# Performance work log

Measured on AMD Instinct MI355X. Metric: run time of the kernel, lower is better.

The kernel has to match this reference:

```python
"""Hybrid parallel-branch decoder layer (Griffin-style gated merge of two causal token mixers).

Per layer:
  h = RMSNorm(x)
  [q | k | v | u | g_attn | g_pool] = h @ w_in          (one combined input projection)
  branch A: MoBA block-sparse causal attention (QK-norm, partial rotary on first quarter of head dims)
  branch B: multi-scale causal pooling mixer (windows 2/4/8/16 per channel group, minus token,
            per-group linear, per-channel scale)
  m = sigmoid(g_attn) * (A @ w_up_attn) + sigmoid(g_pool) * (B @ w_up_pool)
  x = x + m @ w_out
  x = x + relu(RMSNorm(x) @ w_ff1)^2 @ w_ff2

Input  x: (BATCH, SEQ, D_MODEL) float32.
Output  : (BATCH, SEQ, D_MODEL).
"""
import jax, jax.numpy as jnp
from jax import lax

D_MODEL = 1024
BATCH = 8
SEQ = 2048
DEPTH = 1

ATTN_HEADS = 8
HEAD_DIM = 64
ATTN_WIDTH = ATTN_HEADS * HEAD_DIM
MOBA_BLOCK = 256
MOBA_TOPK = 3
ROPE_THETA = 500000.0
ROPE_DIM = HEAD_DIM // 4
QUERY_CHUNK = 16
POOL_WINDOWS = (2, 4, 8, 16)
POOL_GROUPS = len(POOL_WINDOWS)
POOL_GROUP_WIDTH = 128
POOL_WIDTH = POOL_GROUPS * POOL_GROUP_WIDTH
D_FF = 4 * D_MODEL
IN_WIDTH = 3 * ATTN_WIDTH + POOL_WIDTH + 2 * D_MODEL
RMS_EPS = 1e-6


def rms_norm(x, g):
    xf = x.astype(jnp.float32)
    y = xf * lax.rsqrt(jnp.mean(xf * xf, axis=-1, keepdims=True) + RMS_EPS)
    return (y * g.astype(jnp.float32)).astype(x.dtype)


def partial_rope(x, pos):
    half = ROPE_DIM // 2
    inv_freq = ROPE_THETA ** (-jnp.arange(half, dtype=jnp.float32) / half)
    ang = pos.astype(jnp.float32)[:, None] * inv_freq[None, :]
    cos = jnp.cos(ang)[None, :, None, :]
    sin = jnp.sin(ang)[None, :, None, :]
    xr = x[..., :ROPE_DIM].astype(jnp.float32)
    x1, x2 = xr[..., :half], xr[..., half:]
    rot = jnp.concatenate([x1 * cos - x2 * sin, x2 * cos + x1 * sin], axis=-1)
    return jnp.concatenate([rot.astype(x.dtype), x[..., ROPE_DIM:]], axis=-1)


def moba_attention(q, k, v):
    B, H, S, Dh = q.shape
    nb = -(-S // MOBA_BLOCK)
    pad = nb * MOBA_BLOCK - S
    kb = jnp.pad(k, ((0, 0), (0, 0), (0, pad), (0, 0))).reshape(B, H, nb, MOBA_BLOCK, Dh)
    vb = jnp.pad(v, ((0, 0), (0, 0), (0, pad), (0, 0))).reshape(B, H, nb, MOBA_BLOCK, Dh)
    counts = jnp.clip(S - jnp.arange(nb) * MOBA_BLOCK, 1, MOBA_BLOCK).astype(jnp.float32)
    k_mean = jnp.sum(kb.astype(jnp.float32), axis=3) / counts[:, None]
    gate = jnp.einsum('bhsd,bhnd->bhsn', q.astype(jnp.float32), k_mean)
    q_blk = jnp.arange(S) // MOBA_BLOCK
    fully_past = jnp.arange(nb)[None, :] < q_blk[:, None]
    gate = jnp.where(fully_past, gate, -jnp.inf)
    n_sel = min(MOBA_TOPK, nb)
    _, top_idx = lax.top_k(gate, n_sel)
    top_ok = top_idx < q_blk[:, None]

    scale = Dh ** -0.5
    n_chunks = S // QUERY_CHUNK
    bi = jnp.arange(B)[:, None, None, None]
    hi = jnp.arange(H)[None, :, None, None]

    def chunk(c):
        s0 = c * QUERY_CHUNK
        qc = lax.dynamic_slice_in_dim(q, s0, QUERY_CHUNK, axis=2)
        idx = lax.dynamic_slice_in_dim(top_idx, s0, QUERY_CHUNK, axis=2)
        ok = lax.dynamic_slice_in_dim(top_ok, s0, QUERY_CHUNK, axis=2)
        blk = s0 // MOBA_BLOCK
        k_own = lax.dynamic_index_in_dim(kb, blk, axis=2, keepdims=False)
        v_own = lax.dynamic_index_in_dim(vb, blk, axis=2, keepdims=False)
        k_sel = kb[bi, hi, idx]
        v_sel = vb[bi, hi, idx]
        s_own = jnp.einsum('bhqd,bhkd->bhqk', qc, k_own,
                           preferred_element_type=jnp.float32) * scale
        qpos = s0 + jnp.arange(QUERY_CHUNK)
        kpos = blk * MOBA_BLOCK + jnp.arange(MOBA_BLOCK)
        s_own = jnp.where(kpos[None, :] <= qpos[:, None], s_own, -jnp.inf)
        s_sel = jnp.einsum('bhqd,bhqnkd->bhqnk', qc, k_sel,
                           preferred_element_type=jnp.float32) * scale
        s_sel = jnp.where(ok[..., None], s_sel, -jnp.inf)
        s_sel = s_sel.reshape(B, H, QUERY_CHUNK, n_sel * MOBA_BLOCK)
        p = jax.nn.softmax(jnp.concatenate([s_own, s_sel], axis=-1), axis=-1).astype(v.dtype)
        p_own = p[..., :MOBA_BLOCK]
        p_sel = p[..., MOBA_BLOCK:].reshape(B, H, QUERY_CHUNK, n_sel, MOBA_BLOCK)
        o = (jnp.einsum('bhqk,bhkd->bhqd', p_own, v_own, preferred_element_type=jnp.float32)
             + jnp.einsum('bhqnk,bhqnkd->bhqd', p_sel, v_sel, preferred_element_type=jnp.float32))
        return o.astype(q.dtype)

    out = lax.map(chunk, jnp.arange(n_chunks))
    return out.transpose(1, 2, 0, 3, 4).reshape(B, H, S, Dh)


def multiscale_pool(u, w_grp, chan_scale):
    B, S, _ = u.shape
    uf = u.astype(jnp.float32).reshape(B, S, POOL_GROUPS, POOL_GROUP_WIDTH)
    csum = jnp.cumsum(uf, axis=1)
    t = jnp.arange(S)
    pooled = []
    for g, w in enumerate(POOL_WINDOWS):
        c = csum[:, :, g]
        c_lag = jnp.pad(c[:, :S - w], ((0, 0), (w, 0), (0, 0)))
        cnt = jnp.minimum(t + 1, w).astype(jnp.float32)
        pooled.append((c - c_lag) / cnt[None, :, None])
    pooled = jnp.stack(pooled, axis=2) - uf
    y = jnp.einsum('bsgc,gcd->bsgd', pooled, w_grp.astype(jnp.float32))
    y = y.reshape(B, S, POOL_WIDTH) * chan_scale.astype(jnp.float32)
    return y.astype(u.dtype)


def setup_inputs(seed: int = 0) -> dict:
    key = jax.random.key(seed)
    ks = jax.random.split(key, 14)
    f32 = jnp.float32

    def nrm(k, shape, fan_in):
        return jax.random.normal(k, shape, f32) * (fan_in ** -0.5)

    x = jax.random.normal(ks[0], (BATCH, SEQ, D_MODEL), f32)
    norm_mix = 1.0 + 0.02 * jax.random.normal(ks[1], (DEPTH, D_MODEL), f32)
    w_in = nrm(ks[2], (DEPTH, D_MODEL, IN_WIDTH), D_MODEL)
    q_norm = 1.0 + 0.02 * jax.random.normal(ks[3], (DEPTH, HEAD_DIM), f32)
    k_norm = 1.0 + 0.02 * jax.random.normal(ks[4], (DEPTH, HEAD_DIM), f32)
    w_pool_grp = nrm(ks[5], (DEPTH, POOL_GROUPS, POOL_GROUP_WIDTH, POOL_GROUP_WIDTH), POOL_GROUP_WIDTH)
    pool_scale = 1.0 + 0.02 * jax.random.normal(ks[6], (DEPTH, POOL_WIDTH), f32)
    w_up_attn = nrm(ks[7], (DEPTH, ATTN_WIDTH, D_MODEL), ATTN_WIDTH)
    w_up_pool = nrm(ks[8], (DEPTH, POOL_WIDTH, D_MODEL), POOL_WIDTH)
    w_out = nrm(ks[9], (DEPTH, D_MODEL, D_MODEL), D_MODEL)
    norm_mlp = 1.0 + 0.02 * jax.random.normal(ks[10], (DEPTH, D_MODEL), f32)
    w_ff1 = nrm(ks[11], (DEPTH, D_MODEL, D_FF), D_MODEL)
    w_ff2 = nrm(ks[12], (DEPTH, D_FF, D_MODEL), D_FF)
    return {"x": x, "norm_mix": norm_mix, "w_in": w_in, "q_norm": q_norm, "k_norm": k_norm,
            "w_pool_grp": w_pool_grp, "pool_scale": pool_scale, "w_up_attn": w_up_attn,
            "w_up_pool": w_up_pool, "w_out": w_out, "norm_mlp": norm_mlp,
            "w_ff1": w_ff1, "w_ff2": w_ff2}


def reference(x, norm_mix, w_in, q_norm, k_norm, w_pool_grp, pool_scale, w_up_attn,
              w_up_pool, w_out, norm_mlp, w_ff1, w_ff2):
    B, S, _ = x.shape
    pos = jnp.arange(S)
    splits = [ATTN_WIDTH, 2 * ATTN_WIDTH, 3 * ATTN_WIDTH,
              3 * ATTN_WIDTH + POOL_WIDTH, 3 * ATTN_WIDTH + POOL_WIDTH + D_MODEL]
    for l in range(DEPTH):
        h = rms_norm(x, norm_mix[l])
        proj = h @ w_in[l]
        q, k, v, u, g_a, g_p = jnp.split(proj, splits, axis=-1)
        q = partial_rope(rms_norm(q.reshape(B, S, ATTN_HEADS, HEAD_DIM), q_norm[l]), pos)
        k = partial_rope(rms_norm(k.reshape(B, S, ATTN_HEADS, HEAD_DIM), k_norm[l]), pos)
        v = v.reshape(B, S, ATTN_HEADS, HEAD_DIM)
        o_attn = moba_attention(q.transpose(0, 2, 1, 3), k.transpose(0, 2, 1, 3),
                                v.transpose(0, 2, 1, 3))
        o_attn = o_attn.transpose(0, 2, 1, 3).reshape(B, S, ATTN_WIDTH)
        o_pool = multiscale_pool(u, w_pool_grp[l], pool_scale[l])
        gate_a = jax.nn.sigmoid(g_a.astype(jnp.float32))
        gate_p = jax.nn.sigmoid(g_p.astype(jnp.float32))
        merged = (gate_a * (o_attn @ w_up_attn[l]).astype(jnp.float32)
                  + gate_p * (o_pool @ w_up_pool[l]).astype(jnp.float32)).astype(x.dtype)
        x = x + merged @ w_out[l]
        h2 = rms_norm(x, norm_mlp[l])
        x = x + jnp.square(jax.nn.relu(h2 @ w_ff1[l])) @ w_ff2[l]
    return x
```

## Files before the change

kernel.hip:

```cpp
#include <hip/hip_runtime.h>
#include <hip/hip_cooperative_groups.h>
#include <cstdio>
#include <cstdint>
namespace cg = cooperative_groups;
#ifndef MK_N_LAUNCHES
#define MK_N_LAUNCHES 1
#endif
namespace pg8 {
#define PG8_LAS __attribute__((address_space(3)))
typedef unsigned short bf16_t;
typedef short bf16x8 __attribute__((ext_vector_type(8)));
typedef float f32x4 __attribute__((ext_vector_type(4)));
typedef unsigned u32x4 __attribute__((ext_vector_type(4)));
constexpr int BM = 256, BK = 64, HALF = 128, HTB = HALF * BK * 2  , STAGE_BYTES = 8 * HTB, NXCD = 8, WGM = 8;

__host__ __device__ __forceinline__ int lds_byte(int r, int c) { const int st = (r >> 4) * 2 + (c >> 5), rr = r & 15, cc = c & 31, ob = rr * 64 + cc * 2; return st * 1024 + (ob ^ (((ob >> 9) & 1) << 5)); }
__host__ __device__ __forceinline__ void stage_rc(int b, int& R, int& C) { const int st = b / 1024, sb = b % 1024, swz = sb ^ (((sb >> 9) & 1) << 5); R = (st >> 1) * 16 + swz / 64; C = (st & 1) * 32 + (swz % 64) / 2; }
__host__ __device__ __forceinline__ int perm32(int rho) { const int n = rho >> 4, i = rho & 15; return 8 * (i >> 2) + 4 * n + (i & 3); }

struct Unit { int pm, pn, part; };
struct Gemm { const bf16_t* A0; const bf16_t* A1; const bf16_t* B0; const bf16_t* B1; int M, N, K; };

struct StaticOrder {
    int nM, nN, nwg, G, c;
// ... 3 lines not shown
        int wgid = (int)L; { const int q = nwg / NXCD, r = nwg % NXCD, xcd = wgid % NXCD, off = wgid / NXCD; wgid = (xcd < r ? xcd * (q + 1) : r * (q + 1) + (xcd - r) * q) + off; }
        const int nig = WGM * nN, gid = wgid / nig, fm = gid * WGM, gsz = (nM - fm) < WGM ? (nM - fm) : WGM;
        u.pm = fm + ((wgid % nig) % gsz); u.pn = (wgid % nig) / gsz; u.part = 0; return true;
    }
};
struct DualOrder {
    StaticOrder s;
    __host__ __device__ bool next(int i, Unit& u) const { if (!s.next(i >> 1, u)) return false; u.part = i & 1; return true; }
};

__device__ __forceinline__ unsigned cvt_pk_bf16(float lo, float hi) { unsigned r; asm volatile("v_cvt_pk_bf16_f32 %0, %1, %2" : "=v"(r) : "v"(lo), "v"(hi)); return r; }
__device__ __forceinline__ u32x4 pack8(const f32x4& a, const f32x4& b) { u32x4 w; w.x = cvt_pk_bf16(a[0], a[1]); w.y = cvt_pk_bf16(a[2], a[3]); w.z = cvt_pk_bf16(b[0], b[1]); w.w = cvt_pk_bf16(b[2], b[3]); return w; }
__device__ __forceinline__ void unpack8(const u32x4& w, f32x4& a, f32x4& b) {
    a[0] = __uint_as_float(w.x << 16); a[1] = __uint_as_float(w.x & 0xffff0000u); a[2] = __uint_as_float(w.y << 16); a[3] = __uint_as_float(w.y & 0xffff0000u);
    b[0] = __uint_as_float(w.z << 16); b[1] = __uint_as_float(w.z & 0xffff0000u); b[2] = __uint_as_float(w.w << 16); b[3] = __uint_as_float(w.w & 0xffff0000u); }
__device__ __forceinline__ float sigm(float x) { return __builtin_amdgcn_rcpf(1.0f + __expf(-x)); }

constexpr float QSCALE = 0.125f * 1.4426950408889634f;
constexpr float RMS_EPS = 1e-6f;

struct EpiProj {
    static constexpr bool DUAL = false;
    bf16_t* base;     const float *qn, *kn, *rope; float* kmsum;
    __device__ __forceinline__ void operator()(f32x4 (&acc)[2][2][4][2], const Unit& u, int wr, int wc, int fr, int fq) const {
        const int pn = u.pn, row0 = u.pm * BM + wr * 64 + fr;
        if (pn < 4) {
            const bool isk = pn >= 2; const float* nw = isk ? kn : qn; bf16_t* O = base + (size_t)(pn >> 1) * (8u << 20); const float osc = isk ? 1.0f : QSCALE;
            const int head = (pn & 1) * 4 + wc;
            f32x4 w[2][2], ks[2][2];
#pragma unroll
            for (int bj = 0; bj < 2; ++bj)
#pragma unroll
                for (int n = 0; n < 2; ++n) { w[bj][n] = *(const f32x4*)(nw + 32 * bj + 8 * fq + 4 * n); ks[bj][n] = (f32x4){0.f, 0.f, 0.f, 0.f}; }
#pragma unroll
            for (int ai = 0; ai < 2; ++ai)
#pragma unroll
                for (int m = 0; m < 4; ++m) {
                    const int row = row0 + ai * HALF + m * 16, pos = row & 2047;
                    float ss = 0.f;
#pragma unroll
                    for (int bj = 0; bj < 2; ++bj)
#pragma unroll
                        for (int n = 0; n < 2; ++n) { const f32x4 v = acc[ai][bj][m][n]; ss += (v[0] * v[0] + v[1] * v[1]) + (v[2] * v[2] + v[3] * v[3]); }
                    ss += __shfl_xor(ss, 16); ss += __shfl_xor(ss, 32);
                    const float rinv = __builtin_amdgcn_rsqf(ss * (1.0f / 64.0f) + RMS_EPS);
                    f32x4 y[2][2];
#pragma unroll
                    for (int bj = 0; bj < 2; ++bj)
#pragma unroll
                        for (int n = 0; n < 2; ++n) y[bj][n] = acc[ai][bj][m][n] * rinv * w[bj][n];
                    const float* rp = rope + pos * 16;
#pragma unroll
                    for (int n = 0; n < 2; ++n) {
                        const f32x4 c = *(const f32x4*)(rp + 4 * n), s = *(const f32x4*)(rp + 8 + 4 * n); f32x4 p;
#pragma unroll
                        for (int j = 0; j < 4; ++j) p[j] = __shfl_xor(y[0][n][j], 16);
                        const f32x4 r0 = y[0][n] * c - p * s, r1 = y[0][n] * c + p * s;
                        if (fq == 0) y[0][n] = r0; else if (fq == 1) y[0][n] = r1;
                    }
                    if (isk) {
#pragma unroll
                        for (int bj = 0; bj < 2; ++bj)
#pragma unroll
                            for (int n = 0; n < 2; ++n) ks[bj][n] += y[bj][n];
                    }
                    bf16_t* rowp = O + (size_t)row * 512 + head * 64 + 8 * fq;
#pragma unroll
                    for (int bj = 0; bj < 2; ++bj) *(u32x4*)(rowp + 32 * bj) = pack8(y[bj][0] * osc, y[bj][1] * osc);
                }
            if (isk) {
                float* kp = kmsum + ((size_t)u.pm * 8 + head) * 64 + 8 * fq;
#pragma unroll
                for (int bj = 0; bj < 2; ++bj)
#pragma unroll
                    for (int n = 0; n < 2; ++n)
#pragma unroll
                        for (int j = 0; j < 4; ++j) {
                            float v = ks[bj][n][j];
                            v += __shfl_xor(v, 1); v += __shfl_xor(v, 2); v += __shfl_xor(v, 4); v += __shfl_xor(v, 8);
                            if (fr == 0) atomicAdd(kp + 32 * bj + 4 * n + j, v);
                        }
            }
        } else {
            const bool sg = pn >= 8;
            bf16_t* O = sg ? base + (size_t)(32u << 20) + (size_t)((pn - 8) >> 2) * (16u << 20) : base + (size_t)(pn >> 1) * (8u << 20);
            const int ldc = sg ? 1024 : 512, cb = sg ? ((pn - 8) & 3) * 256 : (pn & 1) * 256;
            const int col0 = cb + wc * 64 + 8 * fq;
#pragma unroll
            for (int ai = 0; ai < 2; ++ai)
#pragma unroll
                for (int m = 0; m < 4; ++m) {
                    bf16_t* rowp = O + (size_t)(row0 + ai * HALF + m * 16) * ldc + col0;
#pragma unroll
                    for (int bj = 0; bj < 2; ++bj) {
                        f32x4 v0 = acc[ai][bj][m][0], v1 = acc[ai][bj][m][1];
                        if (sg) {
#pragma unroll
                            for (int j = 0; j < 4; ++j) { v0[j] = sigm(v0[j]); v1[j] = sigm(v1[j]); }
                        }
                        *(u32x4*)(rowp + 32 * bj) = pack8(v0, v1);
                    }
                }
        }
    }
};

struct EpiMerge {
    static constexpr bool DUAL = true;
    const bf16_t *GA, *GP; bf16_t* MG;
    __device__ __forceinline__ void operator()(f32x4 (&acc)[2][2][4][2], const Unit& u, int wr, int wc, int fr, int fq) const {
        const int row0 = u.pm * BM + wr * 64 + fr, col0 = u.pn * BM + wc * 64 + 8 * fq;
#pragma unroll
        for (int ai = 0; ai < 2; ++ai)
#pragma unroll
            for (int m = 0; m < 4; ++m) {
                const size_t off = (size_t)(row0 + ai * HALF + m * 16) * 1024 + col0;
#pragma unroll
                for (int bj = 0; bj < 2; ++bj) {
                    f32x4 p0, p1; unpack8(*(const u32x4*)(GP + off + 32 * bj), p0, p1);
                    if (u.part == 0) {
                        f32x4 a0, a1; unpack8(*(const u32x4*)(GA + off + 32 * bj), a0, a1);
#pragma unroll
                        for (int j = 0; j < 4; ++j) { acc[ai][bj][m][0][j] *= a0[j] * __builtin_amdgcn_rcpf(p0[j]); acc[ai][bj][m][1][j] *= a1[j] * __builtin_amdgcn_rcpf(p1[j]); }
                    } else {
                        *(u32x4*)(MG + off + 32 * bj) = pack8(acc[ai][bj][m][0] * p0, acc[ai][bj][m][1] * p1);
                    }
                }
            }
    }
};

struct EpiX1 {
    static constexpr bool DUAL = false;
    const float* x; bf16_t* X1; float* rowss;
    __device__ __forceinline__ void operator()(f32x4 (&acc)[2][2][4][2], const Unit& u, int wr, int wc, int fr, int fq) const {
        const int row0 = u.pm * BM + wr * 64 + fr, col0 = u.pn * BM + wc * 64 + 8 * fq;
#pragma unroll
        for (int ai = 0; ai < 2; ++ai)
#pragma unroll
            for (int m = 0; m < 4; ++m) {
                const int row = row0 + ai * HALF + m * 16; const size_t off = (size_t)row * 1024 + col0; float ss = 0.f;
#pragma unroll
                for (int bj = 0; bj < 2; ++bj) {
                    const f32x4 v0 = *(const f32x4*)(x + off + 32 * bj) + acc[ai][bj][m][0], v1 = *(const f32x4*)(x + off + 32 * bj + 4) + acc[ai][bj][m][1];
                    ss += (v0[0] * v0[0] + v0[1] * v0[1]) + (v0[2] * v0[2] + v0[3] * v0[3]) + (v1[0] * v1[0] + v1[1] * v1[1]) + (v1[2] * v1[2] + v1[3] * v1[3]);
                    *(u32x4*)(X1 + off + 32 * bj) = pack8(v0, v1);
                }
                ss += __shfl_xor(ss, 16); ss += __shfl_xor(ss, 32);
                if (fq == 0) atomicAdd(rowss + row, ss);
            }
    }
};

struct EpiRelu2 {
    static constexpr bool DUAL = false;
    const float* rowss; bf16_t* H;
    __device__ __forceinline__ void operator()(f32x4 (&acc)[2][2][4][2], const Unit& u, int wr, int wc, int fr, int fq) const {
        const int row0 = u.pm * BM + wr * 64 + fr, col0 = u.pn * BM + wc * 64 + 8 * fq;
#pragma unroll
        for (int ai = 0; ai < 2; ++ai)
#pragma unroll
            for (int m = 0; m < 4; ++m) {
                const int row = row0 + ai * HALF + m * 16; const float rstd = __builtin_amdgcn_rsqf(rowss[row] * (1.0f / 1024.0f) + RMS_EPS);
                bf16_t* rowp = H + (size_t)row * 4096 + col0;
#pragma unroll
                for (int bj = 0; bj < 2; ++bj) {
                    f32x4 v0 = acc[ai][bj][m][0] * rstd, v1 = acc[ai][bj][m][1] * rstd;
#pragma unroll
                    for (int j = 0; j < 4; ++j) { const float a = fmaxf(v0[j], 0.f), b = fmaxf(v1[j], 0.f); v0[j] = a * a; v1[j] = b * b; }
                    *(u32x4*)(rowp + 32 * bj) = pack8(v0, v1);
                }
            }
    }
};

struct EpiOut {
    static constexpr bool DUAL = false;
    const bf16_t* X1; float* out;
    __device__ __forceinline__ void operator()(f32x4 (&acc)[2][2][4][2], const Unit& u, int wr, int wc, int fr, int fq) const {
        const int row0 = u.pm * BM + wr * 64 + fr, col0 = u.pn * BM + wc * 64 + 8 * fq;
#pragma unroll
        for (int ai = 0; ai < 2; ++ai)
#pragma unroll
            for (int m = 0; m < 4; ++m) {
                const size_t off = (size_t)(row0 + ai * HALF + m * 16) * 1024 + col0;
#pragma unroll
                for (int bj = 0; bj < 2; ++bj) {
                    f32x4 a, b; unpack8(*(const u32x4*)(X1 + off + 32 * bj), a, b);
                    *(f32x4*)(out + off + 32 * bj) = a + acc[ai][bj][m][0]; *(f32x4*)(out + off + 32 * bj + 4) = b + acc[ai][bj][m][1];
                }
            }
    }
};

template <class Epi, class Sched, bool ALIGN_EPI = false, bool SP2 = false>
__device__ __forceinline__ void gemm_phase(PG8_LAS unsigned char* lds, const Gemm g, const Sched& S, const Epi& E) {
    const int tid = threadIdx.x, wid = __builtin_amdgcn_readfirstlane(tid >> 6), lane = tid & 63, wr = wid >> 2, wc = wid & 3, fr = lane & 15, fq = lane >> 4;
    const int K = g.K, nt = K / BK;
    unsigned voffA[2], voffB[2];
#pragma unroll
    for (int i = 0; i < 2; ++i) { int R, C; stage_rc(tid * 16 + i * 8192, R, C); const int Rb = 64 * (R >> 5) + perm32(R & 31);
        voffA[i] = (unsigned)(R * K + C) * 2u; voffB[i] = (unsigned)(Rb * K + C) * 2u; }
    const size_t kstep = (size_t)(BK * 2);
    const size_t hstep = (size_t)HALF * K * 2; const size_t hstepB = (size_t)32 * K * 2;
    const size_t tstep = 2 * hstep;
    const unsigned ldsw = (unsigned)wid * 1024u;
    const int aoff = lds_byte(wr * 64 + fr, fq * 8), boff = lds_byte(wc * 32 + fr, fq * 8);
#define PG8_SA(b, h) (((b) * 2 + (h)) * HTB)
#define PG8_SB(b, h) ((4 + (b) * 2 + (h)) * HTB)
// ... 314 lines not shown
  { float sacc=pB0[0]+pB0[1]; _Pragma("unroll") for(int r=2;r<16;++r)sacc+=pB0[r]; _Pragma("unroll") for(int r=0;r<16;++r)sacc+=pB1[r]; l_reg+=sacc;
    pw0=(u32x4){PKW(pB0,0),PKW(pB0,2),PKW(pB0,4),PKW(pB0,6)};pw1=(u32x4){PKW(pB0,8),PKW(pB0,10),PKW(pB0,12),PKW(pB0,14)};pw2=(u32x4){PKW(pB1,0),PKW(pB1,2),PKW(pB1,4),PKW(pB1,6)};pw3=(u32x4){PKW(pB1,8),PKW(pB1,10),PKW(pB1,12),PKW(pB1,14)};
    SBAR(); pv(o,vb0+sl_cur,PAF(0),PAF(1),PAF(2),PAF(3)); }
  #undef PKW
  #undef PAF
  #undef VFR
  #undef PIN
  #undef MX3
  #undef GAPA
  #undef GAPB
  #undef EX
  #undef VRD
  #undef KRD
  #undef STEP
  #undef ENDW
  {auto rr=__builtin_amdgcn_permlane32_swap(__float_as_uint(l_reg),__float_as_uint(l_reg),false,false);l_reg=__uint_as_float(rr[0])+__uint_as_float(rr[1]);}
  if(hi==0)wsf[32+r32]=l_reg;asm volatile("s_waitcnt lgkmcnt(0)":::"memory");
  float rli[16];
  #pragma unroll
  for(int r=0;r<16;++r)rli[r]=__builtin_amdgcn_rcpf(wsf[32+crow(r,hi)]);
  bf16*Ow=O+(rowbase+q0+wid*QBLK)*DM+h*D;
  { bf16*stg=(bf16*)(shm+LDS_OST)+wid*2048;
    #pragma unroll
    for(int r=0;r<16;++r){const int orow=crow(r,hi);
      #pragma unroll
      for(int d0=0;d0<2;++d0)stg[orow*64+d0*32+r32]=__float2bfloat16(o[d0][r]*rli[r]);}
    asm volatile("s_waitcnt lgkmcnt(0)":::"memory");
    #pragma unroll
    for(int i=0;i<4;++i){const int row=i*8+(lane>>3),ch=lane&7; const u32x4 v=*(const u32x4*)(stg+row*64+ch*8); ATTN_STORE16(Ow+(long)row*DM+ch*8,v);} }
  asm volatile("s_waitcnt lgkmcnt(0)\n\ts_barrier":::"memory");
  #undef TM
  #undef DMA_K
  #undef DMA_V
  #undef CMASK
  #undef START
  #undef RESC
  #undef ROT
}
constexpr int ATTN_LDS_BYTES=LDS_BYTES;
struct AttnTensors { const bf16* Q; const bf16* K; const bf16* V; bf16* O; const float* kmsum; };
struct AttnUnit { int bh; int qb; };
struct StaticOrder {
  int vcu;
  __device__ __forceinline__ explicit StaticOrder(int grid,int block):vcu((block%8)*(grid/8)+block/8){}
  __device__ __forceinline__ bool next(int i,AttnUnit&u)const{ if(i>=2)return false; const int s=vcu&3; u.bh=vcu>>2; u.qb=(i==0)?7-s:s; return true; }
};
template<class Sched,int THRL=8> __device__ __forceinline__ void attn_phase(char*lds,const AttnTensors&T,const Sched&S){
  AttnUnit u;
  for(int i=0;S.next(i,u);++i){ attn_unit<THRL>(u.bh/NHEAD,u.bh%NHEAD,u.qb,T.Q,T.K,T.V,T.O,T.kmsum,lds); }
}
#undef SBAR
#undef WAIT_BAR
}
constexpr int NWAVES = 8;
constexpr int N_LAUNCHES = MK_N_LAUNCHES;
constexpr int PER_PHASE = 7;
constexpr int BATCH = 8, SEQ = 2048, D = 1024, H = 8, HD = 64, AW = 512, PW = 512, FF = 4096, INW = 4096;
constexpr int M = BATCH * SEQ;
constexpr size_t MiB = 1u << 20;
constexpr size_t WS_CTL = 0, CTL_ZERO_BYTES = 1 * MiB;
constexpr size_t WS_KMSUM = 0, WS_ROWSS = 256 * 1024, WS_BAR = 512 * 1024;
constexpr size_t WS_WIN = 1 * MiB, WS_W1 = 9 * MiB, WS_W2 = 17 * MiB, WS_WOUT = 25 * MiB, WS_WUA = 27 * MiB, WS_WUP = 28 * MiB;
constexpr size_t WS_ROPE = 29 * MiB;
constexpr size_t WS_XN = 32 * MiB;
constexpr size_t WS_Q = 64 * MiB, WS_K = 80 * MiB, WS_V = 96 * MiB, WS_U = 112 * MiB, WS_GA = 128 * MiB, WS_GP = 160 * MiB;
constexpr size_t WS_H = 64 * MiB;
static_assert(WS_K - WS_Q == 16 * MiB && WS_V - WS_Q == 32 * MiB && WS_U - WS_Q == 48 * MiB && WS_GA - WS_Q == 64 * MiB && WS_GP - WS_GA == 32 * MiB, "EpiProj address arithmetic");
constexpr size_t WS_OA = 192 * MiB, WS_PL = 208 * MiB, WS_MG = 224 * MiB, WS_END = 256 * MiB;
constexpr int RING_BYTES = 131072, LDS_BYTES = 147456;

#define GAS __attribute__((address_space(1)))
#define LAS __attribute__((address_space(3)))
typedef unsigned short bf16;
typedef unsigned v4u __attribute__((ext_vector_type(4)));
typedef float f32x4 __attribute__((ext_vector_type(4)));
#define LDS_WAIT() asm volatile("s_waitcnt lgkmcnt(0)" ::: "memory")
__device__ __forceinline__ unsigned f2bf(float f) { unsigned u = __builtin_bit_cast(unsigned, f); return (u + 0x7fffu + ((u >> 16) & 1u)) >> 16; }
__device__ __forceinline__ unsigned pk2(float lo, float hi) { return f2bf(lo) | (f2bf(hi) << 16); }
__device__ __forceinline__ float wave_sum(float v) {
#pragma unroll
    for (int o = 1; o < 64; o <<= 1) v += __shfl_xor(v, o);
    return v;
}
__device__ __forceinline__ void p0_transpose_item(const float* W, int K, int N, bf16* WT, LAS float* scr, int item, int lane, const float* kscale = nullptr) {
    const int nblk = N / 32, kb = item / nblk, nb = item % nblk, k0 = 64 * kb, n0 = 32 * nb;
#pragma unroll 8
    for (int i = 0; i < 32; ++i) { const int kk = 2 * i + (lane >> 5); scr[kk * 33 + (lane & 31)] = W[(size_t)(k0 + kk) * N + n0 + (lane & 31)] * (kscale ? kscale[k0 + kk] : 1.0f); }
    LDS_WAIT(); asm volatile("" ::: "memory");
    const int c = lane & 7;
#pragma unroll
    for (int j = 0; j < 4; ++j) { const int n = (lane >> 3) + 8 * j; const LAS float* s = scr + (8 * c) * 33 + n;
        v4u o; o.x = pk2(s[0 * 33], s[1 * 33]); o.y = pk2(s[2 * 33], s[3 * 33]); o.z = pk2(s[4 * 33], s[5 * 33]); o.w = pk2(s[6 * 33], s[7 * 33]);
        *(GAS v4u*)(WT + (size_t)(n0 + n) * K + k0 + 8 * c) = o; }
    LDS_WAIT(); asm volatile("" ::: "memory");
}

#define RLX_AGENT __ATOMIC_RELAXED, __HIP_MEMORY_SCOPE_AGENT
#define XB_TMO      128
#define XB_XCNT(j)  (256  + 64 * (j))
#define XB_XSUB(j)  (1280 + 64 * (j))
#define XB_XGEN(j)  (2304 + 64 * (j))
#define XB_TOP      3328
#define XB_TOPGEN   3392
#define XCD_BAR_WORDS 3456
#define XB_SPIN_CAP (1u << 18)

__device__ __forceinline__ unsigned xb_ld(unsigned* p)              { return __hip_atomic_load(p, __ATOMIC_RELAXED, __HIP_MEMORY_SCOPE_AGENT); }
__device__ __forceinline__ unsigned xb_add(unsigned* p, unsigned v) { return __hip_atomic_fetch_add(p, v, __ATOMIC_RELAXED, __HIP_MEMORY_SCOPE_AGENT); }
__device__ __forceinline__ unsigned xb_xcc_id() { return (unsigned)__builtin_amdgcn_s_getreg((3 << 11) | 20) & 0xFu; }
#define XB_SPIN(cond, bar) do { unsigned _sp = 0; while (cond) { __builtin_amdgcn_s_sleep(1); \
    if ((++_sp & 255u) == 0u) { if (xb_ld(&(bar)[XB_TMO])) break; if (_sp > XB_SPIN_CAP) { atomicAdd(&(bar)[XB_TMO], 1u); break; } } } } while (0)

struct XcdBarrier {
    unsigned* bar; unsigned x;
    volatile LAS unsigned* st;
};

__device__ __forceinline__ XcdBarrier xcd_barrier_post(unsigned* bar, volatile LAS unsigned* st) {
    XcdBarrier b; b.bar = bar; b.x = xb_xcc_id(); b.st = st;
    if (threadIdx.x == 0) (void)xb_add(&bar[XB_XCNT(b.x)], 1u);
    return b;
}
__device__ __forceinline__ void xcd_barrier_complete(unsigned* bar, unsigned x, unsigned& nloc, unsigned& nx) {
    const unsigned G = gridDim.x * gridDim.y * gridDim.z;
    unsigned sum, cnt, mine, sp = 0u;
    for (;;) {
        sum = 0u; cnt = 0u; mine = 0u;
#pragma unroll
        for (unsigned j = 0; j < 16; ++j) { const unsigned c = xb_ld(&bar[XB_XCNT(j)]); sum += c; cnt += (c > 0u) ? 1u : 0u; mine = (j == x) ? c : mine; }
        if (sum == G) break;
        __builtin_amdgcn_s_sleep(1);
        if ((++sp & 255u) == 0u) { if (xb_ld(&bar[XB_TMO])) break; if (sp > XB_SPIN_CAP) { atomicAdd(&bar[XB_TMO], 1u); break; } }
    }
    nloc = mine > 0u ? mine : 1u; nx = cnt > 0u ? cnt : 1u;
}

__device__ __forceinline__ void xcd_barrier(const XcdBarrier& b) {
    asm volatile("s_waitcnt vmcnt(0)" ::: "memory");
    __syncthreads();
    if (threadIdx.x == 0) {
        unsigned* bar = b.bar;
        __builtin_amdgcn_s_waitcnt(0);
        unsigned nloc = b.st[0], nx = b.st[1];
        if (nloc == 0u) { xcd_barrier_complete(bar, b.x, nloc, nx); b.st[0] = nloc; b.st[1] = nx; }
        const unsigned old = xb_add(&bar[XB_XSUB(b.x)], 1u);
        const unsigned gen = old / nloc;
        if (old + 1u == (gen + 1u) * nloc) {
            __builtin_amdgcn_fence(__ATOMIC_RELEASE, "agent");
            asm volatile("s_waitcnt vmcnt(0)" ::: "memory");
            const unsigned og = xb_add(&bar[XB_TOP], 1u);
            const unsigned tg = og / nx;
            if (og + 1u == (tg + 1u) * nx) xb_add(&bar[XB_TOPGEN], 1u);
            else XB_SPIN(xb_ld(&bar[XB_TOPGEN]) == tg, bar);
            __builtin_amdgcn_fence(__ATOMIC_ACQUIRE, "agent");
            xb_add(&bar[XB_XGEN(b.x)], 1u);
            asm volatile("s_waitcnt vmcnt(0)" ::: "memory");
        } else {
            XB_SPIN(xb_ld(&bar[XB_XGEN(b.x)]) == gen, bar);
            __builtin_amdgcn_fence(__ATOMIC_ACQUIRE, "agent");
            asm volatile("s_waitcnt vmcnt(0)" ::: "memory");
        }
    }
    __syncthreads();
}

template <int W> __device__ __forceinline__ void pool_item(const bf16* U, bf16* PL, int g, int rb, int lane_) {
    int ln = lane_; asm volatile("" : "+v"(ln));
    const int r0 = rb + (ln >> 4) * 8, ch = g * 128 + (ln & 15) * 8, t0 = r0 & (SEQ - 1);
    pg8::u32x4 raw[W + 7];
#pragma unroll
    for (int k = 0; k < W + 7; ++k) { const int d = k - (W - 1); const bool ok = (t0 + d) >= 0; const pg8::u32x4 v = *(const pg8::u32x4*)(U + (size_t)(ok ? r0 + d : r0) * PW + ch); raw[k] = ok ? v : (pg8::u32x4){0u, 0u, 0u, 0u}; }
    f32x4 s0 = {0.f, 0.f, 0.f, 0.f}, s1 = {0.f, 0.f, 0.f, 0.f};
#pragma unroll
    for (int k = 0; k < W - 1; ++k) { f32x4 a, b; pg8::unpack8(raw[k], a, b); s0 += a; s1 += b; }
#pragma unroll
    for (int r = 0; r < 8; ++r) {
        f32x4 a, b; pg8::unpack8(raw[W - 1 + r], a, b); s0 += a; s1 += b;
        const int cnt = (t0 + r + 1 < W) ? (t0 + r + 1) : W; const float rc = 1.0f / (float)cnt;
        *(pg8::u32x4*)(PL + (size_t)(r0 + r) * PW + ch) = pg8::pack8(s0 * rc - a, s1 * rc - b);
        f32x4 c, d; pg8::unpack8(raw[r], c, d); s0 -= c; s1 -= d;
    }
}

struct Args { const float* in[13]; float* out; unsigned char* ws; int ph_lo, ph_hi; };

__global__ void __launch_bounds__(NWAVES * 64, 2) mk_fwd(Args args) {
    extern __shared__ __attribute__((aligned(16))) unsigned char lds[];
    LAS unsigned char* ldsl = (LAS unsigned char*)lds;
    const int tid = threadIdx.x, lane = tid & 63, wave = __builtin_amdgcn_readfirstlane(tid >> 6);
    const int G = gridDim.x; const int bx = blockIdx.x; const int vcu = (G % 8 == 0) ? (bx % 8) * (G / 8) + bx / 8 : bx;
    typedef const __attribute__((address_space(4))) Args* KArgs;
    const KArgs ka0 = (KArgs)__builtin_amdgcn_kernarg_segment_ptr();
#define KA_BEGIN() KArgs ka = ka0; asm volatile("" : "+s"(ka)); unsigned char* ws = ka->ws; (void)ws
#define WSP(T, off) ((T*)(ws + (off)))
    const int lo = ka0->ph_lo, hi = ka0->ph_hi;
#ifndef ONLY_PH
#define ONLY_PH -1
#endif
#define IN(k) ((ONLY_PH < 0 || ONLY_PH == (k)) && lo <= (k) && (k) < hi)
#define BOTH(k) (IN(k) && IN((k) + 1))
#define GRID_BAR(k) do { xcd_barrier(bar); } while (0)
    if (hi > 1000) cg::this_grid().sync();
    if (tid < 32) ((LAS unsigned*)(ldsl + RING_BYTES))[tid] = 0u;
    __syncthreads();
    XcdBarrier bar = xcd_barrier_post((unsigned*)(ka0->ws + WS_BAR), (volatile LAS unsigned*)(ldsl + RING_BYTES) + 8);
    const int gw = vcu * NWAVES + wave, NGW = G * NWAVES;

    if (IN(0)) {
        KA_BEGIN();
        const float* x = ka->in[0]; const float* norm_mix = ka->in[1]; const float* w_in = ka->in[2]; const float* w_grp = ka->in[5]; const float* pool_scale = ka->in[6];
        const float* norm_mlp = ka->in[10]; const float* w_ua = ka->in[7]; const float* w_up = ka->in[8]; const float* w_out = ka->in[9]; const float* w_ff1 = ka->in[11]; const float* w_ff2 = ka->in[12];
        bf16 *Win_t = WSP(bf16, WS_WIN), *W1_t = WSP(bf16, WS_W1), *W2_t = WSP(bf16, WS_W2), *Wout_t = WSP(bf16, WS_WOUT), *Wua_t = WSP(bf16, WS_WUA), *Wup_t = WSP(bf16, WS_WUP), *XN = WSP(bf16, WS_XN); float* rope = WSP(float, WS_ROPE);
        LAS float* scr = (LAS float*)(ldsl + wave * 16384);
        constexpr int I_IN = (D / 64) * (INW / 32), I_UA = (AW / 64) * (D / 32), I_OUT = (D / 64) * (D / 32), I_1 = (D / 64) * (FF / 32), I_2 = (FF / 64) * (D / 32);
        constexpr int NITEMS = I_IN + I_UA + I_OUT + I_1 + I_2;
        for (int it = gw; it < NITEMS; it += NGW) {
            int r = it;
            if (r < I_IN) { p0_transpose_item(w_in, D, INW, Win_t, scr, r, lane); continue; } r -= I_IN;
            if (r < I_UA) { p0_transpose_item(w_ua, AW, D, Wua_t, scr, r, lane); continue; } r -= I_UA;
            if (r < I_OUT) { p0_transpose_item(w_out, D, D, Wout_t, scr, r, lane); continue; } r -= I_OUT;
            if (r < I_1) { p0_transpose_item(w_ff1, D, FF, W1_t, scr, r, lane, norm_mlp); continue; } r -= I_1;
            p0_transpose_item(w_ff2, FF, D, W2_t, scr, r, lane);
        }
        for (int it = gw; it < 64 * 16; it += NGW) {
            const int c8 = (it >> 4) * 8, g = c8 >> 7, cl = c8 & 127, n = (it & 15) * 64 + lane;
            float a[8];
#pragma unroll
            for (int j = 0; j < 8; ++j) a[j] = 0.f;
            const float* Wg = w_grp + (size_t)g * 128 * 128 + (size_t)cl * 128;
            for (int d = 0; d < 128; ++d) {
                const float w = w_up[(size_t)(g * 128 + d) * D + n] * pool_scale[g * 128 + d];
#pragma unroll
                for (int j = 0; j < 8; ++j) a[j] += Wg[j * 128 + d] * w;
            }
            v4u o; o.x = pk2(a[0], a[1]); o.y = pk2(a[2], a[3]); o.z = pk2(a[4], a[5]); o.w = pk2(a[6], a[7]);
            *(GAS v4u*)(Wup_t + (size_t)n * PW + c8) = o;
        }
        for (int e = gw * 64 + lane; e < SEQ * 8; e += NGW * 64) {
            const int pos = e >> 3, i = e & 7;
            const float inv_freq = exp2f(-(float)i * 0.125f * 18.931568569324174f);
            const float ang = (float)pos * inv_freq;
            const float k = rintf(ang * 0.15915494309189535f);
            float r = fmaf(-k, 6.2831854820251465f, ang); r = fmaf(-k, -1.7484555e-07f, r);
            rope[pos * 16 + i] = cosf(r); rope[pos * 16 + 8 + i] = sinf(r);
        }
        for (int m = gw; m < M; m += NGW) {
            const GAS f32x4* xr = (const GAS f32x4*)(x + (size_t)m * D) + lane; f32x4 v[4]; float s2 = 0.f;
#pragma unroll
            for (int j = 0; j < 4; ++j) { v[j] = xr[64 * j]; s2 += (v[j].x * v[j].x + v[j].y * v[j].y) + (v[j].z * v[j].z + v[j].w * v[j].w); }
            const float rstd = 1.0f / sqrtf(wave_sum(s2) * (1.f / D) + 1e-6f);
            GAS unsigned long long* o8 = (GAS unsigned long long*)(XN + (size_t)m * D) + lane;
#pragma unroll
            for (int j = 0; j < 4; ++j) { const f32x4 gm = *((const GAS f32x4*)norm_mix + lane + 64 * j);
                o8[64 * j] = (unsigned long long)pk2(v[j].x * rstd * gm.x, v[j].y * rstd * gm.y) | ((unsigned long long)pk2(v[j].z * rstd * gm.z, v[j].w * rstd * gm.w) << 32); }
        }
        if (BOTH(0)) GRID_BAR(0);
    }

    if (IN(1)) {
        KA_BEGIN();
        pg8::Gemm g{WSP(bf16, WS_XN), WSP(bf16, WS_XN), WSP(bf16, WS_WIN), WSP(bf16, WS_WIN), M, INW, D}; pg8::StaticOrder S; S.init(M, INW, G, bx);
        pg8::EpiProj E{WSP(bf16, WS_Q), ka->in[3], ka->in[4], WSP(float, WS_ROPE), WSP(float, WS_KMSUM)};
        pg8::gemm_phase<pg8::EpiProj, pg8::StaticOrder, true, true>(ldsl, g, S, E);
        if (BOTH(1)) GRID_BAR(1);
    }

    if (IN(2)) {
        KA_BEGIN();
        const attn_body::AttnTensors AT{WSP(const attn_body::bf16, WS_Q), WSP(const attn_body::bf16, WS_K), WSP(const attn_body::bf16, WS_V), WSP(attn_body::bf16, WS_OA), WSP(const float, WS_KMSUM)};
        const bf16* Ub = WSP(const bf16, WS_U); bf16* PLb = WSP(bf16, WS_PL);
        const attn_body::StaticOrder S(G, bx);
        attn_body::attn_phase<attn_body::StaticOrder>((char*)lds, AT, S);
        for (int it = gw; it < 4 * (M / 32); it += NGW) {
            const int g = it & 3, rb = (it >> 2) * 32;
            if (g == 0) pool_item<2>(Ub, PLb, 0, rb, lane); else if (g == 1) pool_item<4>(Ub, PLb, 1, rb, lane); else if (g == 2) pool_item<8>(Ub, PLb, 2, rb, lane); else pool_item<16>(Ub, PLb, 3, rb, lane);
        }
        if (BOTH(2)) GRID_BAR(2);
    }

    if (IN(3)) {
        KA_BEGIN();
        pg8::Gemm g{WSP(bf16, WS_OA), WSP(bf16, WS_PL), WSP(bf16, WS_WUA), WSP(bf16, WS_WUP), M, D, AW}; pg8::DualOrder S; S.s.init(M, D, G, bx);
        pg8::EpiMerge E{WSP(bf16, WS_GA), WSP(bf16, WS_GP), WSP(bf16, WS_MG)};
        pg8::gemm_phase<pg8::EpiMerge, pg8::DualOrder, true, true>(ldsl, g, S, E);
        if (BOTH(3)) GRID_BAR(3);
    }

    if (IN(4)) {
        KA_BEGIN();
        pg8::Gemm g{WSP(bf16, WS_MG), WSP(bf16, WS_MG), WSP(bf16, WS_WOUT), WSP(bf16, WS_WOUT), M, D, D}; pg8::StaticOrder S; S.init(M, D, G, bx);
        pg8::EpiX1 E{ka->in[0], WSP(bf16, WS_XN), WSP(float, WS_ROWSS)};
        pg8::gemm_phase<pg8::EpiX1, pg8::StaticOrder, true, true>(ldsl, g, S, E);
        if (BOTH(4)) GRID_BAR(4);
    }

    if (IN(5)) {
        KA_BEGIN();
        pg8::Gemm g{WSP(bf16, WS_XN), WSP(bf16, WS_XN), WSP(bf16, WS_W1), WSP(bf16, WS_W1), M, FF, D}; pg8::StaticOrder S; S.init(M, FF, G, bx);
        pg8::EpiRelu2 E{WSP(float, WS_ROWSS), WSP(bf16, WS_H)};
        pg8::gemm_phase<pg8::EpiRelu2, pg8::StaticOrder, true, true>(ldsl, g, S, E);
        if (BOTH(5)) GRID_BAR(5);
    }

    if (IN(6)) {
        KA_BEGIN();
        pg8::Gemm g{WSP(bf16, WS_H), WSP(bf16, WS_H), WSP(bf16, WS_W2), WSP(bf16, WS_W2), M, D, FF}; pg8::StaticOrder S; S.init(M, D, G, bx);
        pg8::EpiOut E{WSP(bf16, WS_XN), ka->out};
        pg8::gemm_phase<pg8::EpiOut, pg8::StaticOrder, true, true>(ldsl, g, S, E);
    }
#undef IN
#undef BOTH
}

extern "C" void kernel_launch(void* const* d_in, const int* in_sizes, int n_in, void* d_out, int out_size, void* d_ws, size_t ws_size, hipStream_t stream) {
    static int grid = 0;
    if (grid == 0) {
        if (n_in != 13 || in_sizes[0] != M * D || out_size != M * D || ws_size < WS_END) { fprintf(stderr, "kernel_launch: unexpected shapes (n_in %d, in0 %d, out %d, ws %zu)\n", n_in, n_in > 0 ? in_sizes[0] : -1, out_size, ws_size); grid = -1; return; }
        int dev = 0, cus = 0, per_cu = 0;
        if (hipGetDevice(&dev) != hipSuccess || hipDeviceGetAttribute(&cus, hipDeviceAttributeMultiprocessorCount, dev) != hipSuccess) { grid = -1; return; }
        if (hipFuncSetAttribute((const void*)mk_fwd, hipFuncAttributeMaxDynamicSharedMemorySize, LDS_BYTES) != hipSuccess) { fprintf(stderr, "kernel_launch: hipFuncSetAttribute failed\n"); grid = -1; return; }
        if (hipOccupancyMaxActiveBlocksPerMultiprocessor(&per_cu, (const void*)mk_fwd, NWAVES * 64, LDS_BYTES) != hipSuccess || per_cu < 1) { fprintf(stderr, "kernel_launch: occupancy query says %d\n", per_cu); per_cu = 1; }
        (void)hipGetLastError();
        grid = cus;
    }
    if (grid < 0) return;
    (void)hipMemsetAsync((char*)d_ws + WS_CTL, 0, CTL_ZERO_BYTES, stream);
    Args a{};
    for (int i = 0; i < 13; ++i) a.in[i] = (const float*)d_in[i];
    a.out = (float*)d_out; a.ws = (unsigned char*)d_ws;
    if (N_LAUNCHES == 1) {
        a.ph_lo = 0; a.ph_hi = PER_PHASE;
        void* kargs[] = {&a};
        hipError_t e = hipLaunchCooperativeKernel((const void*)mk_fwd, dim3(grid), dim3(NWAVES * 64), kargs, LDS_BYTES, stream);
        if (e != hipSuccess) fprintf(stderr, "kernel_launch: cooperative launch failed: %s (grid %d)\n", hipGetErrorString(e), grid);
    } else {
        for (int li = 0; li < PER_PHASE; ++li) {
            a.ph_lo = li; a.ph_hi = li + 1;
// ... 5 lines not shown
```

Before: 616.6 us.

## Precompute gate ratio in projection epilogue and software-pipeline weight prep phase

The input-projection weights are column-permuted so each output tile holds interleaved g_attn and g_pool columns. Its epilogue can then write the gate ratio sigmoid(g_a)/sigmoid(g_p) and sigmoid(g_p) directly, so the merge epilogue does one load and multiply instead of two loads and a reciprocal. The prep phase double-buffers weight-transpose loads in registers to overlap global reads with LDS work, batches eight rows per wave in the RMSNorm, and splits the pool-weight fold into smaller items with 16-wide load batches. The cost is higher register pressure and a more complex column permutation that must line up exactly with the epilogue addressing.

```diff
diff --git a/kernel.hip b/kernel.hip
--- a/kernel.hip
+++ b/kernel.hip
@@ -109,34 +109,44 @@
                         }
             }
         } else {
-            const bool sg = pn >= 8;
-            bf16_t* O = sg ? base + (size_t)(32u << 20) + (size_t)((pn - 8) >> 2) * (16u << 20) : base + (size_t)(pn >> 1) * (8u << 20);
-            const int ldc = sg ? 1024 : 512, cb = sg ? ((pn - 8) & 3) * 256 : (pn & 1) * 256;
-            const int col0 = cb + wc * 64 + 8 * fq;
+            if (pn >= 8) {
+                bf16_t* Rp = base + (size_t)(32u << 20) + (size_t)row0 * 1024 + (pn - 8) * 128 + wc * 32 + 8 * fq;
+#pragma unroll
+                for (int ai = 0; ai < 2; ++ai)
+#pragma unroll
+                    for (int m = 0; m < 4; ++m) {
+                        f32x4 r0, r1, p0, p1;
+#pragma unroll
+                        for (int j = 0; j < 4; ++j) {
+                            const float ea0 = __expf(-acc[ai][0][m][0][j]), ea1 = __expf(-acc[ai][0][m][1][j]), ep0 = __expf(-acc[ai][1][m][0][j]), ep1 = __expf(-acc[ai][1][m][1][j]);
+                            r0[j] = (1.0f + ep0) * __builtin_amdgcn_rcpf(1.0f + ea0); r1[j] = (1.0f + ep1) * __builtin_amdgcn_rcpf(1.0f + ea1);
+                            p0[j] = __builtin_amdgcn_rcpf(1.0f + ep0); p1[j] = __builtin_amdgcn_rcpf(1.0f + ep1);
+                        }
+                        bf16_t* rowp = Rp + (size_t)(ai * HALF + m * 16) * 1024;
+                        *(u32x4*)rowp = pack8(r0, r1); *(u32x4*)(rowp + (size_t)(16u << 20)) = pack8(p0, p1);
+                    }
+            } else {
+            bf16_t* O = base + (size_t)(pn >> 1) * (8u << 20);
+            const int col0 = (pn & 1) * 256 + wc * 64 + 8 * fq;
 #pragma unroll
             for (int ai = 0; ai < 2; ++ai)
 #pragma unroll
                 for (int m = 0; m < 4; ++m) {
-                    bf16_t* rowp = O + (size_t)(row0 + ai * HALF + m * 16) * ldc + col0;
-#pragma unroll
-                    for (int bj = 0; bj < 2; ++bj) {
-                        f32x4 v0 = acc[ai][bj][m][0], v1 = acc[ai][bj][m][1];
-                        if (sg) {
-#pragma unroll
-                            for (int j = 0; j < 4; ++j) { v0[j] = sigm(v0[j]); v1[j] = sigm(v1[j]); }
-                        }
-                        *(u32x4*)(rowp + 32 * bj) = pack8(v0, v1);
-                    }
+                    bf16_t* rowp = O + (size_t)(row0 + ai * HALF + m * 16) * 512 + col0;
+#pragma unroll
+                    for (int bj = 0; bj < 2; ++bj) *(u32x4*)(rowp + 32 * bj) = pack8(acc[ai][bj][m][0], acc[ai][bj][m][1]);
                 }
+            }
         }
     }
 };
 
 struct EpiMerge {
     static constexpr bool DUAL = true;
-    const bf16_t *GA, *GP; bf16_t* MG;
+    const bf16_t *R, *GP; bf16_t* MG;
     __device__ __forceinline__ void operator()(f32x4 (&acc)[2][2][4][2], const Unit& u, int wr, int wc, int fr, int fq) const {
         const int row0 = u.pm * BM + wr * 64 + fr, col0 = u.pn * BM + wc * 64 + 8 * fq;
+        const bf16_t* G = u.part == 0 ? R : GP;
 #pragma unroll
         for (int ai = 0; ai < 2; ++ai)
 #pragma unroll
@@ -144,14 +154,9 @@
                 const size_t off = (size_t)(row0 + ai * HALF + m * 16) * 1024 + col0;
 #pragma unroll
                 for (int bj = 0; bj < 2; ++bj) {
-                    f32x4 p0, p1; unpack8(*(const u32x4*)(GP + off + 32 * bj), p0, p1);
-                    if (u.part == 0) {
-                        f32x4 a0, a1; unpack8(*(const u32x4*)(GA + off + 32 * bj), a0, a1);
-#pragma unroll
-                        for (int j = 0; j < 4; ++j) { acc[ai][bj][m][0][j] *= a0[j] * __builtin_amdgcn_rcpf(p0[j]); acc[ai][bj][m][1][j] *= a1[j] * __builtin_amdgcn_rcpf(p1[j]); }
-                    } else {
-                        *(u32x4*)(MG + off + 32 * bj) = pack8(acc[ai][bj][m][0] * p0, acc[ai][bj][m][1] * p1);
-                    }
+                    f32x4 p0, p1; unpack8(*(const u32x4*)(G + off + 32 * bj), p0, p1);
+                    if (u.part == 0) { acc[ai][bj][m][0] *= p0; acc[ai][bj][m][1] *= p1; }
+                    else *(u32x4*)(MG + off + 32 * bj) = pack8(acc[ai][bj][m][0] * p0, acc[ai][bj][m][1] * p1);
                 }
             }
     }
@@ -632,16 +637,30 @@
     for (int o = 1; o < 64; o <<= 1) v += __shfl_xor(v, o);
     return v;
 }
-__device__ __forceinline__ void p0_transpose_item(const float* W, int K, int N, bf16* WT, LAS float* scr, int item, int lane, const float* kscale = nullptr) {
-    const int nblk = N / 32, kb = item / nblk, nb = item % nblk, k0 = 64 * kb, n0 = 32 * nb;
-#pragma unroll 8
-    for (int i = 0; i < 32; ++i) { const int kk = 2 * i + (lane >> 5); scr[kk * 33 + (lane & 31)] = W[(size_t)(k0 + kk) * N + n0 + (lane & 31)] * (kscale ? kscale[k0 + kk] : 1.0f); }
+struct TrItem { const float* W; bf16* WT; const float* ks; int K, N, item, gperm; };
+__device__ __forceinline__ void tr_load(const TrItem& t, float (&v)[32], int lane) {
+    const int nblk = t.N / 32, kb = t.item / nblk, nb = t.item % nblk, k0 = 64 * kb, n0 = 32 * nb;
+    const float* src = t.W + (size_t)(k0 + (lane >> 5)) * t.N + n0 + (lane & 31);
+#pragma unroll
+    for (int i = 0; i < 32; ++i) v[i] = src[(size_t)(2 * i) * t.N];
+}
+__device__ __forceinline__ void tr_finish(const TrItem& t, const float (&v)[32], LAS float* scr, int lane) {
+    const int nblk = t.N / 32, kb = t.item / nblk, nb = t.item % nblk, k0 = 64 * kb, n0 = 32 * nb;
+    if (t.ks) {
+#pragma unroll
+        for (int i = 0; i < 32; ++i) { const int kk = 2 * i + (lane >> 5); scr[kk * 33 + (lane & 31)] = v[i] * t.ks[k0 + kk]; }
+    } else {
+#pragma unroll
+        for (int i = 0; i < 32; ++i) { const int kk = 2 * i + (lane >> 5); scr[kk * 33 + (lane & 31)] = v[i]; }
+    }
     LDS_WAIT(); asm volatile("" ::: "memory");
+    int nrow0 = n0;
+    if (t.gperm && n0 >= 2048) { const int cc = (n0 - 2048) & 1023, gg = (n0 - 2048) >> 10; nrow0 = 2048 + 256 * (cc >> 7) + 64 * ((cc >> 5) & 3) + 32 * gg; }
     const int c = lane & 7;
 #pragma unroll
     for (int j = 0; j < 4; ++j) { const int n = (lane >> 3) + 8 * j; const LAS float* s = scr + (8 * c) * 33 + n;
         v4u o; o.x = pk2(s[0 * 33], s[1 * 33]); o.y = pk2(s[2 * 33], s[3 * 33]); o.z = pk2(s[4 * 33], s[5 * 33]); o.w = pk2(s[6 * 33], s[7 * 33]);
-        *(GAS v4u*)(WT + (size_t)(n0 + n) * K + k0 + 8 * c) = o; }
+        *(GAS v4u*)(t.WT + (size_t)(nrow0 + n) * t.K + k0 + 8 * c) = o; }
     LDS_WAIT(); asm volatile("" ::: "memory");
 }
 
@@ -762,29 +781,66 @@
         const float* norm_mlp = ka->in[10]; const float* w_ua = ka->in[7]; const float* w_up = ka->in[8]; const float* w_out = ka->in[9]; const float* w_ff1 = ka->in[11]; const float* w_ff2 = ka->in[12];
         bf16 *Win_t = WSP(bf16, WS_WIN), *W1_t = WSP(bf16, WS_W1), *W2_t = WSP(bf16, WS_W2), *Wout_t = WSP(bf16, WS_WOUT), *Wua_t = WSP(bf16, WS_WUA), *Wup_t = WSP(bf16, WS_WUP), *XN = WSP(bf16, WS_XN); float* rope = WSP(float, WS_ROPE);
         LAS float* scr = (LAS float*)(ldsl + wave * 16384);
-        constexpr int I_IN = (D / 64) * (INW / 32), I_UA = (AW / 64) * (D / 32), I_OUT = (D / 64) * (D / 32), I_1 = (D / 64) * (FF / 32), I_2 = (FF / 64) * (D / 32);
-        constexpr int NITEMS = I_IN + I_UA + I_OUT + I_1 + I_2;
-        for (int it = gw; it < NITEMS; it += NGW) {
-            int r = it;
-            if (r < I_IN) { p0_transpose_item(w_in, D, INW, Win_t, scr, r, lane); continue; } r -= I_IN;
-            if (r < I_UA) { p0_transpose_item(w_ua, AW, D, Wua_t, scr, r, lane); continue; } r -= I_UA;
-            if (r < I_OUT) { p0_transpose_item(w_out, D, D, Wout_t, scr, r, lane); continue; } r -= I_OUT;
-            if (r < I_1) { p0_transpose_item(w_ff1, D, FF, W1_t, scr, r, lane, norm_mlp); continue; } r -= I_1;
-            p0_transpose_item(w_ff2, FF, D, W2_t, scr, r, lane);
+        {
+            f32x4 gm[4];
+#pragma unroll
+            for (int j = 0; j < 4; ++j) gm[j] = *((const GAS f32x4*)norm_mix + lane + 64 * j);
+            for (int m0 = gw; m0 < M; m0 += 8 * NGW) {
+                f32x4 v[8][4];
+#pragma unroll
+                for (int r = 0; r < 8; ++r) { const int m = m0 + r * NGW; const GAS f32x4* xr = (const GAS f32x4*)(x + (size_t)(m < M ? m : m0) * D) + lane;
+#pragma unroll
+                    for (int j = 0; j < 4; ++j) v[r][j] = xr[64 * j]; }
+#pragma unroll
+                for (int r = 0; r < 8; ++r) { const int m = m0 + r * NGW; float s2 = 0.f;
+#pragma unroll
+                    for (int j = 0; j < 4; ++j) s2 += (v[r][j].x * v[r][j].x + v[r][j].y * v[r][j].y) + (v[r][j].z * v[r][j].z + v[r][j].w * v[r][j].w);
+                    const float rstd = 1.0f / sqrtf(wave_sum(s2) * (1.f / D) + 1e-6f);
+                    if (m < M) { GAS unsigned long long* o8 = (GAS unsigned long long*)(XN + (size_t)m * D) + lane;
+#pragma unroll
+                        for (int j = 0; j < 4; ++j) o8[64 * j] = (unsigned long long)pk2(v[r][j].x * rstd * gm[j].x, v[r][j].y * rstd * gm[j].y) | ((unsigned long long)pk2(v[r][j].z * rstd * gm[j].z, v[r][j].w * rstd * gm[j].w) << 32); }
+                }
+            }
         }
-        for (int it = gw; it < 64 * 16; it += NGW) {
-            const int c8 = (it >> 4) * 8, g = c8 >> 7, cl = c8 & 127, n = (it & 15) * 64 + lane;
-            float a[8];
-#pragma unroll
-            for (int j = 0; j < 8; ++j) a[j] = 0.f;
+        {
+            constexpr int I_IN = (D / 64) * (INW / 32), I_UA = (AW / 64) * (D / 32), I_OUT = (D / 64) * (D / 32), I_1 = (D / 64) * (FF / 32), I_2 = (FF / 64) * (D / 32);
+            constexpr int NITEMS = I_IN + I_UA + I_OUT + I_1 + I_2;
+            auto mk = [&](int it) -> TrItem {
+                int r = it; TrItem t; t.ks = nullptr; t.gperm = 0;
+                if (r < I_IN) { t.W = w_in; t.WT = Win_t; t.K = D; t.N = INW; t.item = r; t.gperm = 1; return t; } r -= I_IN;
+                if (r < I_UA) { t.W = w_ua; t.WT = Wua_t; t.K = AW; t.N = D; t.item = r; return t; } r -= I_UA;
+                if (r < I_OUT) { t.W = w_out; t.WT = Wout_t; t.K = D; t.N = D; t.item = r; return t; } r -= I_OUT;
+                if (r < I_1) { t.W = w_ff1; t.WT = W1_t; t.K = D; t.N = FF; t.item = r; t.ks = norm_mlp; return t; } r -= I_1;
+                t.W = w_ff2; t.WT = W2_t; t.K = FF; t.N = D; t.item = r; return t; };
+            float va[32], vb[32];
+            int it = gw;
+            TrItem ta, tb;
+            if (it < NITEMS) { ta = mk(it); tr_load(ta, va, lane); }
+            while (it < NITEMS) {
+                const int itb = it + NGW;
+                if (itb < NITEMS) { tb = mk(itb); tr_load(tb, vb, lane); }
+                tr_finish(ta, va, scr, lane);
+                if (itb >= NITEMS) break;
+                const int ita = itb + NGW;
+                if (ita < NITEMS) { ta = mk(ita); tr_load(ta, va, lane); }
+                tr_finish(tb, vb, scr, lane);
+                it = ita;
+            }
+        }
+        for (int it = gw; it < 128 * 16; it += NGW) {
+            const int c4 = (it >> 4) * 4, g = c4 >> 7, cl = c4 & 127, n = (it & 15) * 64 + lane;
+            float a[4] = {0.f, 0.f, 0.f, 0.f};
             const float* Wg = w_grp + (size_t)g * 128 * 128 + (size_t)cl * 128;
-            for (int d = 0; d < 128; ++d) {
-                const float w = w_up[(size_t)(g * 128 + d) * D + n] * pool_scale[g * 128 + d];
-#pragma unroll
-                for (int j = 0; j < 8; ++j) a[j] += Wg[j * 128 + d] * w;
+            for (int d0 = 0; d0 < 128; d0 += 16) {
+                float w[16];
+#pragma unroll
+                for (int dd = 0; dd < 16; ++dd) w[dd] = w_up[(size_t)(g * 128 + d0 + dd) * D + n];
+#pragma unroll
+                for (int dd = 0; dd < 16; ++dd) { const float ws_ = w[dd] * pool_scale[g * 128 + d0 + dd];
+#pragma unroll
+                    for (int j = 0; j < 4; ++j) a[j] += Wg[j * 128 + d0 + dd] * ws_; }
             }
-            v4u o; o.x = pk2(a[0], a[1]); o.y = pk2(a[2], a[3]); o.z = pk2(a[4], a[5]); o.w = pk2(a[6], a[7]);
-            *(GAS v4u*)(Wup_t + (size_t)n * PW + c8) = o;
+            *(GAS unsigned long long*)(Wup_t + (size_t)n * PW + c4) = (unsigned long long)pk2(a[0], a[1]) | ((unsigned long long)pk2(a[2], a[3]) << 32);
         }
         for (int e = gw * 64 + lane; e < SEQ * 8; e += NGW * 64) {
             const int pos = e >> 3, i = e & 7;
@@ -793,16 +849,6 @@
             const float k = rintf(ang * 0.15915494309189535f);
             float r = fmaf(-k, 6.2831854820251465f, ang); r = fmaf(-k, -1.7484555e-07f, r);
             rope[pos * 16 + i] = cosf(r); rope[pos * 16 + 8 + i] = sinf(r);
-        }
-        for (int m = gw; m < M; m += NGW) {
-            const GAS f32x4* xr = (const GAS f32x4*)(x + (size_t)m * D) + lane; f32x4 v[4]; float s2 = 0.f;
-#pragma unroll
-            for (int j = 0; j < 4; ++j) { v[j] = xr[64 * j]; s2 += (v[j].x * v[j].x + v[j].y * v[j].y) + (v[j].z * v[j].z + v[j].w * v[j].w); }
-            const float rstd = 1.0f / sqrtf(wave_sum(s2) * (1.f / D) + 1e-6f);
-            GAS unsigned long long* o8 = (GAS unsigned long long*)(XN + (size_t)m * D) + lane;
-#pragma unroll
-            for (int j = 0; j < 4; ++j) { const f32x4 gm = *((const GAS f32x4*)norm_mix + lane + 64 * j);
-                o8[64 * j] = (unsigned long long)pk2(v[j].x * rstd * gm.x, v[j].y * rstd * gm.y) | ((unsigned long long)pk2(v[j].z * rstd * gm.z, v[j].w * rstd * gm.w) << 32); }
         }
         if (BOTH(0)) GRID_BAR(0);
     }
```

Measured after the change: 597.1 us. 1.03x faster.
